# Performance work log

Hardware: AMD Instinct MI355X
Metric: run time of the kernel (lower is better)

## Reference

```python
"""Hybrid bidirectional encoder layer (parallel gated branches), applied to two request groups with shared weights.

Per layer:  h = RMSNorm(x);  z = h @ W_in  (one combined projection, columns partitioned among
  Fourier groups, Fourier SiLU gate, neighbourhood-attention q/k/v, NA SiLU gate, memory-attention q,
  memory SiLU gate, and the three per-channel merge gates).
  branch F : Re(FFT2 over (positions, group channels)) per channel group, * silu(gate), -> D_MODEL
  branch NA: 2-D neighbourhood attention over the token grid (window min(8,ROWS) x 16, clamped),
             learned per-head relative-position bias, * silu(gate), -> D_MODEL
  branch CA: cross-attention into 256 memory tokens, * silu(gate), -> D_MODEL
  merged = sum_b sigmoid(g_b) * branch_b ;  x = x + merged @ W_out
After DEPTH layers: final RMSNorm.

Inputs : x_prompt (BATCH, SEQ, D_MODEL), x_sample (DEC_BATCH, DEC_SEQ, D_MODEL),
         mem_prompt (BATCH, 256, D_MODEL), mem_sample (DEC_BATCH, 256, D_MODEL), weights.
Outputs: (y_prompt (BATCH, SEQ, D_MODEL), y_sample (DEC_BATCH, DEC_SEQ, D_MODEL)).
"""
import jax, jax.numpy as jnp
from jax import lax
import numpy as np

D_MODEL = 1024
BATCH = 8
SEQ = 8192
DEPTH = 1
DEC_BATCH = 16
DEC_SEQ = 4096

GRID_W = 64
N_MEM = 256
F_GROUPS = 4
F_GROUP_DIM = 96
F_WIDTH = F_GROUPS * F_GROUP_DIM
NA_HEADS = 6
NA_HEAD_DIM = 64
NA_WIDTH = NA_HEADS * NA_HEAD_DIM
CA_HEADS = 4
CA_HEAD_DIM = 64
CA_WIDTH = CA_HEADS * CA_HEAD_DIM
NA_KH_MAX = 8
NA_KW = 16
NA_QBLK = 16
NA_KBLK = 32
N_BRANCH = 3
IN_SPLITS = (F_WIDTH, F_WIDTH, 3 * NA_WIDTH, NA_WIDTH, CA_WIDTH, CA_WIDTH, N_BRANCH * D_MODEL)
IN_WIDTH = F_WIDTH * 2 + NA_WIDTH * 4 + CA_WIDTH * 2 + N_BRANCH * D_MODEL
EPS = 1e-6
NEG = -1e30


def rmsnorm(x, g):
    xf = x.astype(jnp.float32)
    y = xf * lax.rsqrt(jnp.mean(xf * xf, axis=-1, keepdims=True) + EPS)
    return (y * g.astype(jnp.float32)).astype(x.dtype)


def fourier_mix(u):
    B, S, _ = u.shape
    ug = u.reshape(B, S, F_GROUPS, F_GROUP_DIM).astype(jnp.float32)
    yr = jnp.fft.fft2(ug, axes=(1, 3), norm="ortho").real
    return yr.reshape(B, S, F_WIDTH).astype(u.dtype)


def na_indices(rows):
    kh = min(NA_KH_MAX, rows)
    r = np.arange(rows)
    rs = np.clip(r - kh // 2, 0, rows - kh)
    row_idx = rs[:, None] + np.arange(kh)[None, :]
    dr = row_idx - r[:, None] + (NA_KH_MAX - 1)
    nj = GRID_W // NA_QBLK
    j = np.arange(nj)
    c0 = np.clip(j * NA_QBLK - NA_KW // 2, 0, GRID_W - NA_KBLK)
    col_idx = c0[:, None] + np.arange(NA_KBLK)[None, :]
    c = j[:, None] * NA_QBLK + np.arange(NA_QBLK)[None, :]
    cs = np.clip(c - NA_KW // 2, 0, GRID_W - NA_KW)
    rel = col_idx[:, None, :] - cs[:, :, None]
    valid = (rel >= 0) & (rel < NA_KW)
    dc = np.clip(col_idx[:, None, :] - c[:, :, None] + (NA_KW - 1), 0, 2 * NA_KW - 2)
    return row_idx, dr, col_idx, valid, dc


def neighborhood_attention(q, k, v, rpb):
    B, S, H, Dh = q.shape
    rows = S // GRID_W
    row_idx, dr, col_idx, valid, dc = na_indices(rows)
    nj = GRID_W // NA_QBLK
    qb = q.reshape(B, rows, nj, NA_QBLK, H, Dh)
    ridx = row_idx[:, None, :, None]
    cidx = col_idx[None, :, None, :]
    kg = k.reshape(B, rows, GRID_W, H, Dh)[:, ridx, cidx]
    vg = v.reshape(B, rows, GRID_W, H, Dh)[:, ridx, cidx]
    s = jnp.einsum('brjqhd,brjkwhd->bhrjqkw', qb, kg).astype(jnp.float32) * (Dh ** -0.5)
    bias = rpb.astype(jnp.float32)[:, dr[:, None, None, :, None], dc[None, :, :, None, :]]
    mask = jnp.asarray(valid)[None, :, :, None, :]
    s = jnp.where(mask, s + bias[None], NEG)
    sh = s.shape
    p = jax.nn.softmax(s.reshape(sh[:5] + (sh[5] * sh[6],)), axis=-1).reshape(sh)
    o = jnp.einsum('bhrjqkw,brjkwhd->brjqhd', p.astype(v.dtype), vg)
    return o.reshape(B, S, H * Dh)


def memory_attention(q, k, v):
    B, S, H, Dh = q.shape
    s = jnp.einsum('bshd,bmhd->bhsm', q, k).astype(jnp.float32) * (Dh ** -0.5)
    p = jax.nn.softmax(s, axis=-1).astype(v.dtype)
    return jnp.einsum('bhsm,bmhd->bshd', p, v).reshape(B, S, H * Dh)


def hybrid_layer(x, mem, g_norm, w_in, rpb, g_mem, w_mem_kv, w_f_out, w_na_out, w_ca_out, w_out):
    B, S, D = x.shape
    h = rmsnorm(x, g_norm)
    z = h @ w_in
    cuts = [int(c) for c in np.cumsum(IN_SPLITS)[:-1]]
    u_f, gate_f, qkv_na, gate_na, q_ca, gate_ca, g_merge = jnp.split(z, cuts, axis=-1)
    y_f = (fourier_mix(u_f) * jax.nn.silu(gate_f)) @ w_f_out
    qkv = qkv_na.reshape(B, S, 3, NA_HEADS, NA_HEAD_DIM)
    o_na = neighborhood_attention(qkv[:, :, 0], qkv[:, :, 1], qkv[:, :, 2], rpb)
    y_na = (o_na * jax.nn.silu(gate_na)) @ w_na_out
    M = mem.shape[1]
    kv = (rmsnorm(mem, g_mem) @ w_mem_kv).reshape(B, M, 2, CA_HEADS, CA_HEAD_DIM)
    o_ca = memory_attention(q_ca.reshape(B, S, CA_HEADS, CA_HEAD_DIM), kv[:, :, 0], kv[:, :, 1])
    y_ca = (o_ca * jax.nn.silu(gate_ca)) @ w_ca_out
    gm = jax.nn.sigmoid(g_merge).reshape(B, S, N_BRANCH, D)
    merged = gm[:, :, 0] * y_f + gm[:, :, 1] * y_na + gm[:, :, 2] * y_ca
    return x + merged @ w_out


def trunk(x, mem, g_norm, w_in, na_rpb, g_mem, w_mem_kv, w_f_out, w_na_out, w_ca_out, w_out, g_final):
    for l in range(DEPTH):
        x = hybrid_layer(x, mem, g_norm[l], w_in[l], na_rpb[l], g_mem[l], w_mem_kv[l],
                         w_f_out[l], w_na_out[l], w_ca_out[l], w_out[l])
    return rmsnorm(x, g_final)


def setup_inputs(seed: int = 0) -> dict:
    key = jax.random.key(seed)
    ks = jax.random.split(key, 16)
    f32 = jnp.float32
    nrm = lambda k, shape, s: jax.random.normal(k, shape, f32) * s
    return {
        "x_prompt": nrm(ks[0], (BATCH, SEQ, D_MODEL), 1.0),
        "x_sample": nrm(ks[1], (DEC_BATCH, DEC_SEQ, D_MODEL), 1.0),
        "mem_prompt": nrm(ks[2], (BATCH, N_MEM, D_MODEL), 1.0),
        "mem_sample": nrm(ks[3], (DEC_BATCH, N_MEM, D_MODEL), 1.0),
        "g_norm": 1.0 + nrm(ks[4], (DEPTH, D_MODEL), 0.02),
        "w_in": nrm(ks[5], (DEPTH, D_MODEL, IN_WIDTH), D_MODEL ** -0.5),
        "na_rpb": nrm(ks[6], (DEPTH, NA_HEADS, 2 * NA_KH_MAX - 1, 2 * NA_KW - 1), 0.1),
        "g_mem": 1.0 + nrm(ks[7], (DEPTH, D_MODEL), 0.02),
        "w_mem_kv": nrm(ks[8], (DEPTH, D_MODEL, 2 * CA_WIDTH), D_MODEL ** -0.5),
        "w_f_out": nrm(ks[9], (DEPTH, F_WIDTH, D_MODEL), F_WIDTH ** -0.5),
        "w_na_out": nrm(ks[10], (DEPTH, NA_WIDTH, D_MODEL), NA_WIDTH ** -0.5),
        "w_ca_out": nrm(ks[11], (DEPTH, CA_WIDTH, D_MODEL), CA_WIDTH ** -0.5),
        "w_out": nrm(ks[12], (DEPTH, D_MODEL, D_MODEL), D_MODEL ** -0.5),
        "g_final": 1.0 + nrm(ks[13], (D_MODEL,), 0.02),
    }


def reference(x_prompt, x_sample, mem_prompt, mem_sample, g_norm, w_in, na_rpb, g_mem, w_mem_kv,
              w_f_out, w_na_out, w_ca_out, w_out, g_final):
    y_prompt = trunk(x_prompt, mem_prompt, g_norm, w_in, na_rpb, g_mem, w_mem_kv,
                     w_f_out, w_na_out, w_ca_out, w_out, g_final)
    y_sample = trunk(x_sample, mem_sample, g_norm, w_in, na_rpb, g_mem, w_mem_kv,
                     w_f_out, w_na_out, w_ca_out, w_out, g_final)
    return (y_prompt, y_sample)
```

## Files before the change

### kernel.hip

```cpp
#include <hip/hip_runtime.h>
#include <hip/hip_cooperative_groups.h>
#include <cstdio>
#include <cstdint>
namespace cg = cooperative_groups;

#ifndef MK_N_LAUNCHES
#define MK_N_LAUNCHES 1
#endif

#define LAS __attribute__((address_space(3)))
#define GAS __attribute__((address_space(1)))
typedef unsigned short bf16_t;
typedef short bf16x8 __attribute__((ext_vector_type(8)));
typedef short s16x4 __attribute__((ext_vector_type(4)));
typedef float f32x4 __attribute__((ext_vector_type(4)));
typedef unsigned u32x4 __attribute__((ext_vector_type(4)));
typedef unsigned u32x2 __attribute__((ext_vector_type(2)));

constexpr int D = 1024, T = 131072, TP = 65536, NZ = 2816, NIN = 5888, NMEMROWS = 6144;
constexpr int C_UF = 0, C_GF = 384, C_Q = 768, C_K = 1152, C_V = 1536, C_GNA = 1920, C_QCA = 2304, C_GCA = 2560;
constexpr float EPS = 1e-6f;
constexpr int NPHASES = 7;
constexpr int LDS_BYTES = 153600;
constexpr int NTHREADS = 512;
// ... 40 lines not shown
__device__ __forceinline__ bf16x8 cat4(s16x4 a, s16x4 b) { return __builtin_shufflevector(a, b, 0, 1, 2, 3, 4, 5, 6, 7); }
__device__ __forceinline__ s16x4 tr_read(LAS unsigned char* p) { return __builtin_amdgcn_ds_read_tr16_b64_v4i16((LAS s16x4*)p); }
__device__ __forceinline__ bf16x8 pack8(f32x4 a, f32x4 b) {
    u32x4 p; p.x = cvt_pk_bf16(a[0], a[1]); p.y = cvt_pk_bf16(a[2], a[3]); p.z = cvt_pk_bf16(b[0], b[1]); p.w = cvt_pk_bf16(b[2], b[3]);
    return __builtin_bit_cast(bf16x8, p);
}

namespace pg8 {
constexpr int BM = 256, BK = 64, HALF = 128, HTB = HALF * BK * 2, STAGE_BYTES = 8 * HTB, NXCD = 8, WGM = 8;
__device__ __forceinline__ int lds_byte(int r, int c) { const int st = (r >> 4) * 2 + (c >> 5), rr = r & 15, cc = c & 31, ob = rr * 64 + cc * 2; return st * 1024 + (ob ^ (((ob >> 9) & 1) << 5)); }
__device__ __forceinline__ void stage_rc(int b, int& R, int& C) { const int st = b / 1024, sb = b % 1024, swz = sb ^ (((sb >> 9) & 1) << 5); R = (st >> 1) * 16 + swz / 64; C = (st & 1) * 32 + (swz % 64) / 2; }
__device__ __forceinline__ int perm32(int rho) { const int n = rho >> 4, i = rho & 15; return 8 * (i >> 2) + 4 * n + (i & 3); }

struct Unit { int pm, pn; };
struct StaticOrder {
    int nM, nN, nwg, G, c;
    __device__ void init(int M, int N, int G_, int c_) { nM = M / BM; nN = N / BM; nwg = nM * nN; G = G_; c = c_; }
    __device__ bool next(int i, Unit& u) const {
        const long L = (long)i * G + c; if (L >= nwg) return false;
        int wgid = (int)L; { const int q = nwg / NXCD, r = nwg % NXCD, xcd = wgid % NXCD, off = wgid / NXCD; wgid = (xcd < r ? xcd * (q + 1) : r * (q + 1) + (xcd - r) * q) + off; }
        const int nig = WGM * nN, gid = wgid / nig, fm = gid * WGM, gsz = (nM - fm) < WGM ? (nM - fm) : WGM;
        u.pm = fm + ((wgid % nig) % gsz); u.pn = (wgid % nig) / gsz; return true;
    }
};
struct Seg { const char* A; const char* B; unsigned lda, ldb; int nt, kind, pm, pn; };

template <int NSEG, class Epi, class Stream>
__device__ __forceinline__ void gemm_stream(LAS unsigned char* lds, const Stream& S, const Epi& E) {
    const int tid = threadIdx.x, wid = __builtin_amdgcn_readfirstlane(tid >> 6), lane = tid & 63, wr = wid >> 2, wc = wid & 3, fr = lane & 15, fq = lane >> 4;
    unsigned Ra0, Rb0, Cc0;
    { int R, C; stage_rc(tid * 16, R, C); Ra0 = (unsigned)R; Rb0 = (unsigned)(Epi::PERM ? ((R & ~31) + perm32(R & 31)) : R); Cc0 = (unsigned)C * 2u; }
    const size_t kstep = (size_t)(BK * 2);
    const unsigned ldsw = (unsigned)wid * 1024u;
    const int aoff = lds_byte(wr * 64 + fr, fq * 8), boff = lds_byte(wc * 32 + fr, fq * 8);
// ... 103 lines not shown
                    *(u32x4*)(rowp + bj * 128) = w; } }
    }
};

struct MergeStream {
    pg8::StaticOrder so; const char *hb, *z1, *win, *wfo, *wna, *wca;
    template <int KK> __device__ __forceinline__ bool seg(int ui, pg8::Seg& s) const { pg8::Unit u; constexpr int k = KK; if (!so.next(ui, u)) return false;
        s.kind = k; s.pm = u.pm; s.pn = u.pn;
        if (k < 3) { s.A = hb + (size_t)u.pm * 256 * (D * 2); s.lda = D * 2; s.B = win + (size_t)(NZ + k * D + u.pn * 256) * (D * 2); s.ldb = D * 2; s.nt = 16; }
        else { s.lda = NZ * 2; const char* a = z1 + (size_t)u.pm * 256 * (NZ * 2);
            if (k == 3) { s.A = a + C_GF * 2; s.B = wfo + (size_t)u.pn * 256 * (384 * 2); s.ldb = 384 * 2; s.nt = 6; }
            else if (k == 4) { s.A = a + C_GNA * 2; s.B = wna + (size_t)u.pn * 256 * (384 * 2); s.ldb = 384 * 2; s.nt = 6; }
            else { s.A = a + C_GCA * 2; s.B = wca + (size_t)u.pn * 256 * (256 * 2); s.ldb = 256 * 2; s.nt = 4; } }
        return true; }
};
struct EpiMerge {
    static constexpr bool PERM = true;
    unsigned char* stash; bf16_t* O;
    template <int KK> static constexpr bool zero_after() { return KK < 3 || KK == 5; }
    template <int KK> __device__ __forceinline__ void run(f32x4 (&acc)[2][2][4][2], const pg8::Seg& u, int wr, int wc, int fr, int fq, int tid) const {
        constexpr int k = KK;
        GAS unsigned char* sbase = (GAS unsigned char*)stash + (size_t)tid * 16; asm volatile("" : "+v"(sbase));
        if constexpr (k < 3) {
            GAS u32x4* st = (GAS u32x4*)(sbase + (size_t)k * 16 * 8192);
#pragma unroll
            for (int ai = 0; ai < 2; ++ai)
#pragma unroll
                for (int bj = 0; bj < 2; ++bj)
#pragma unroll
                    for (int m = 0; m < 4; ++m) { const f32x4 v0 = acc[ai][bj][m][0], v1 = acc[ai][bj][m][1]; u32x4 w;
                        w.x = cvt_pk_bf16(sigmoidf_(v0[0]), sigmoidf_(v0[1])); w.y = cvt_pk_bf16(sigmoidf_(v0[2]), sigmoidf_(v0[3]));
                        w.z = cvt_pk_bf16(sigmoidf_(v1[0]), sigmoidf_(v1[1])); w.w = cvt_pk_bf16(sigmoidf_(v1[2]), sigmoidf_(v1[3]));
                        st[((ai * 2 + bj) * 4 + m) * 512] = w; }
        } else if constexpr (k < 5) {
            const GAS u32x4* sa = (const GAS u32x4*)(sbase + (size_t)(k - 3) * 16 * 8192); const GAS u32x4* sb = (const GAS u32x4*)(sbase + (size_t)(k - 2) * 16 * 8192);
#pragma unroll
            for (int ai = 0; ai < 2; ++ai)
#pragma unroll
                for (int bj = 0; bj < 2; ++bj) {
#pragma unroll
                    for (int m = 0; m < 4; ++m) { const int j16 = (ai * 2 + bj) * 4 + m; const u32x4 a = sa[j16 * 512], b = sb[j16 * 512];
                        f32x4& v0 = acc[ai][bj][m][0]; f32x4& v1 = acc[ai][bj][m][1];
                        v0[0] *= bf_lo(a.x) * __builtin_amdgcn_rcpf(bf_lo(b.x)); v0[1] *= bf_hi(a.x) * __builtin_amdgcn_rcpf(bf_hi(b.x));
                        v0[2] *= bf_lo(a.y) * __builtin_amdgcn_rcpf(bf_lo(b.y)); v0[3] *= bf_hi(a.y) * __builtin_amdgcn_rcpf(bf_hi(b.y));
                        v1[0] *= bf_lo(a.z) * __builtin_amdgcn_rcpf(bf_lo(b.z)); v1[1] *= bf_hi(a.z) * __builtin_amdgcn_rcpf(bf_hi(b.z));
                        v1[2] *= bf_lo(a.w) * __builtin_amdgcn_rcpf(bf_lo(b.w)); v1[3] *= bf_hi(a.w) * __builtin_amdgcn_rcpf(bf_hi(b.w));
                        asm volatile("" : "+v"(acc[ai][bj][m][0]), "+v"(acc[ai][bj][m][1]));
                        if (m & 1) asm volatile("" ::: "memory"); } }
        } else {
            const GAS u32x4* sa = (const GAS u32x4*)(sbase + (size_t)2 * 16 * 8192);
            const int row0 = u.pm * 256 + wr * 64 + fr, col0 = u.pn * 256 + wc * 32 + 8 * fq;
#pragma unroll
            for (int ai = 0; ai < 2; ++ai)
#pragma unroll
                for (int m = 0; m < 4; ++m) { bf16_t* rowp = O + (size_t)(row0 + ai * 128 + m * 16) * D + col0;
#pragma unroll
                    for (int bj = 0; bj < 2; ++bj) { const int j16 = (ai * 2 + bj) * 4 + m; const u32x4 a = sa[j16 * 512]; const f32x4 v0 = acc[ai][bj][m][0], v1 = acc[ai][bj][m][1];
                        u32x4 w; w.x = cvt_pk_bf16(v0[0] * bf_lo(a.x), v0[1] * bf_hi(a.x)); w.y = cvt_pk_bf16(v0[2] * bf_lo(a.y), v0[3] * bf_hi(a.y));
                        w.z = cvt_pk_bf16(v1[0] * bf_lo(a.z), v1[1] * bf_hi(a.z)); w.w = cvt_pk_bf16(v1[2] * bf_lo(a.w), v1[3] * bf_hi(a.w));
                        *(u32x4*)(rowp + bj * 128) = w; } }
        }
    }
};
struct EpiResid {
    static constexpr bool PERM = false;
    const float *xp, *xs; float* out; float* rowss;
    template <int KK> static constexpr bool zero_after() { return true; }
    template <int KK> __device__ __forceinline__ void run(f32x4 (&acc)[2][2][4][2], const pg8::Seg& u, int wr, int wc, int fr, int fq, int) const {
        const int row0 = u.pm * 256 + wr * 64 + fr, col0 = u.pn * 256 + wc * 32 + 4 * fq;
#pragma unroll
        for (int ai = 0; ai < 2; ++ai)
#pragma unroll
            for (int m = 0; m < 4; ++m) { const int r = row0 + ai * 128 + m * 16;
                const float* xr = (r < TP ? xp + (size_t)r * D : xs + (size_t)(r - TP) * D) + col0; float* orow = out + (size_t)r * D + col0; float ss = 0.f;
#pragma unroll
                for (int bj = 0; bj < 2; ++bj)
#pragma unroll
                    for (int n = 0; n < 2; ++n) { const f32x4 xv = *(const f32x4*)(xr + bj * 128 + n * 16); const f32x4 y = xv + acc[ai][bj][m][n];
                        ss += (y[0] * y[0] + y[1] * y[1]) + (y[2] * y[2] + y[3] * y[3]); *(f32x4*)(orow + bj * 128 + n * 16) = y; }
                ss += __shfl_xor(ss, 16); ss += __shfl_xor(ss, 32);
                if (fq == 0) rowss[(size_t)r * 16 + u.pn * 4 + wc] = ss;
                asm volatile("" ::: "memory"); }
    }
};

__device__ __forceinline__ void p0_transpose_item(const float* W, int K, int N, bf16_t* WT, LAS float* scr, int item, int lane) {
    const int nblk = N / 32, kb = item / nblk, nb = item % nblk, k0 = 64 * kb, n0 = 32 * nb;
#pragma unroll 8
    for (int i = 0; i < 32; ++i) { const int kk = 2 * i + (lane >> 5); scr[kk * 33 + (lane & 31)] = W[(size_t)(k0 + kk) * N + n0 + (lane & 31)]; }
    asm volatile("s_waitcnt lgkmcnt(0)" ::: "memory");
    const int c = lane & 7;
#pragma unroll
    for (int j = 0; j < 4; ++j) { const int n = (lane >> 3) + 8 * j; const LAS float* s = scr + (8 * c) * 33 + n;
        u32x4 o; o.x = cvt_pk_bf16(s[0 * 33], s[1 * 33]); o.y = cvt_pk_bf16(s[2 * 33], s[3 * 33]); o.z = cvt_pk_bf16(s[4 * 33], s[5 * 33]); o.w = cvt_pk_bf16(s[6 * 33], s[7 * 33]);
        *(u32x4*)(WT + (size_t)(n0 + n) * K + k0 + 8 * c) = o; }
    asm volatile("s_waitcnt lgkmcnt(0)" ::: "memory");
}
// ... 2 lines not shown
    f32x4 v[4]; float s = 0.f;
#pragma unroll
    for (int j = 0; j < 4; ++j) { v[j] = xr[64 * j]; s += (v[j][0] * v[j][0] + v[j][1] * v[j][1]) + (v[j][2] * v[j][2] + v[j][3] * v[j][3]); }
    const float rstd = 1.0f / sqrtf(wave_sum(s) * (1.0f / D) + EPS);
    u32x2* o8 = (u32x2*)orow + lane;
#pragma unroll
    for (int j = 0; j < 4; ++j) { const f32x4 gv = gr[64 * j]; u32x2 w; w.x = cvt_pk_bf16(v[j][0] * rstd * gv[0], v[j][1] * rstd * gv[1]); w.y = cvt_pk_bf16(v[j][2] * rstd * gv[2], v[j][3] * rstd * gv[3]); o8[64 * j] = w; }
}
__device__ __forceinline__ unsigned short f2bf(float f) { return (unsigned short)(cvt_pk_bf16(f, 0.f) & 0xffffu); }
__device__ __forceinline__ float cosrev(float x) { return __builtin_amdgcn_cosf(x); }
__device__ __forceinline__ float sinrev(float x) { return __builtin_amdgcn_sinf(x); }

__device__ __forceinline__ unsigned kv_off(int key, int chunk) { return (unsigned)(key * 128 + ((chunk ^ (key & 7)) << 4)); }
template <bool NA>
__device__ __forceinline__ void attn16(LAS unsigned char* Kimg, LAS unsigned char* Vimg, const LAS float* rpbs, int kbase, int kstride, const bf16_t* qrow  ,
                                       bf16_t* gate_out  , int fr, int fq, int lane,
                                       int qcol, int c0, int drbase  ) {
    bf16x8 qf[2];
#pragma unroll
    for (int ks = 0; ks < 2; ++ks) qf[ks] = *(const bf16x8*)(qrow + 32 * ks + 8 * fq);
    f32x4 sacc[16];
#pragma unroll
    for (int kb = 0; kb < 16; ++kb) {
        const int key = kbase + (kb >> 1) * kstride + (kb & 1) * 16 + fr;
        f32x4 a = (f32x4){0.f, 0.f, 0.f, 0.f};
#pragma unroll
        for (int ks = 0; ks < 2; ++ks) { const bf16x8 kf = *(const LAS bf16x8*)(Kimg + kv_off(key, 4 * ks + fq)); a = mfma16(kf, qf[ks], a); }
        sacc[kb] = a;
    }
    const float L2E = 1.4426950408889634f * 0.125f;
    float mx = -3.0e38f;
// ... 22 lines not shown
    const int q4 = (lane & 15) >> 2, p4 = lane & 3;
    f32x4 oacc[4];
#pragma unroll
    for (int db = 0; db < 4; ++db) oacc[db] = (f32x4){0.f, 0.f, 0.f, 0.f};
#pragma unroll
    for (int s = 0; s < 8; ++s) {
        const int key0 = kbase + s * kstride + 4 * fq + q4, key1 = key0 + 16;
#pragma unroll
        for (int db = 0; db < 4; ++db) {
            const s16x4 v0 = tr_read(Vimg + kv_off(key0, 2 * db + (p4 >> 1)) + 8 * (p4 & 1));
            const s16x4 v1 = tr_read(Vimg + kv_off(key1, 2 * db + (p4 >> 1)) + 8 * (p4 & 1));
            oacc[db] = mfma16(cat4(v0, v1), pf[s], oacc[db]);
        }
    }
#pragma unroll
    for (int db = 0; db < 4; ++db) { u32x2* gp = (u32x2*)(gate_out + 16 * db + 4 * fq); const u32x2 gv = *gp; u32x2 w;
        w.x = cvt_pk_bf16(oacc[db][0] * inv * siluf_(bf_lo(gv.x)), oacc[db][1] * inv * siluf_(bf_hi(gv.x)));
        w.y = cvt_pk_bf16(oacc[db][2] * inv * siluf_(bf_lo(gv.y)), oacc[db][3] * inv * siluf_(bf_hi(gv.y)));
        *gp = w; }
}

__global__ void __launch_bounds__(NTHREADS) mk_fwd(Args a) {
    extern __shared__ __attribute__((aligned(16))) unsigned char lds_raw[];
    LAS unsigned char* lds = (LAS unsigned char*)lds_raw;
    cg::grid_group grid = cg::this_grid();
    const int tid = threadIdx.x, lane = tid & 63, wid = __builtin_amdgcn_readfirstlane(tid >> 6), fr = lane & 15, fq = lane >> 4;
    const int G = gridDim.x, blk = blockIdx.x;
    unsigned char* ws = a.ws; unsigned char* ob = (unsigned char*)a.out;
    bf16_t* z1 = (bf16_t*)(ws + WS_Z1); bf16_t* merged = (bf16_t*)(ws + WS_MERGED);
    bf16_t* WinT = (bf16_t*)(ws + WS_WIN); bf16_t* WkvT = (bf16_t*)(ws + WS_WKV); bf16_t* WfoT = (bf16_t*)(ws + WS_WFO); bf16_t* WnaT = (bf16_t*)(ws + WS_WNA);
    bf16_t* WcaT = (bf16_t*)(ws + WS_WCA); bf16_t* WoutT = (bf16_t*)(ws + WS_WOUT); bf16_t* kvmem = (bf16_t*)(ws + WS_KVMEM); bf16_t* memn = (bf16_t*)(ws + WS_MEMN);
    float* rowss = (float*)(ws + WS_ROWSS);
    bf16_t* tab64 = (bf16_t*)(ws + WS_TAB64); bf16_t* tab128 = (bf16_t*)(ws + WS_TAB128); bf16_t* tabC = (bf16_t*)(ws + WS_TABC);
    bf16_t* hb = (bf16_t*)(ob + OUT_HB); bf16_t* T2 = (bf16_t*)(ob + OUT_T2);
    const int lo = a.ph_lo, hi = a.ph_hi;
#ifndef SKIPMASK
#define SKIPMASK 0
#endif
#define IN(k) (!((SKIPMASK >> (k)) & 1) && lo <= (k) && (k) < hi)
#define SEAM(k) do { if (IN(k) && IN((k) + 1)) grid.sync(); } while (0)

    if (IN(0)) {
        LAS float* scr = (LAS float*)(lds + wid * 16384);
        const int gw = blk * 8 + wid, NGW = G * 8;
        constexpr int I_IN = 16 * (NIN / 32), I_KV = 16 * 16, I_FO = 6 * 32, I_NA = 6 * 32, I_CA = 4 * 32, I_OUT = 16 * 32;
        constexpr int NITEMS = I_IN + I_KV + I_FO + I_NA + I_CA + I_OUT;
        for (int it = gw; it < NITEMS; it += NGW) {
            int r = it;
            if (r < I_IN) { p0_transpose_item(a.w_in, D, NIN, WinT, scr, r, lane); continue; } r -= I_IN;
            if (r < I_KV) { p0_transpose_item(a.w_kv, D, 512, WkvT, scr, r, lane); continue; } r -= I_KV;
            if (r < I_FO) { p0_transpose_item(a.w_fo, 384, D, WfoT, scr, r, lane); continue; } r -= I_FO;
            if (r < I_NA) { p0_transpose_item(a.w_na, 384, D, WnaT, scr, r, lane); continue; } r -= I_NA;
            if (r < I_CA) { p0_transpose_item(a.w_ca, 256, D, WcaT, scr, r, lane); continue; } r -= I_CA;
            p0_transpose_item(a.w_out, D, D, WoutT, scr, r, lane);
        }
        for (int m = gw; m < T; m += NGW) rms_row_to_bf16(m < TP ? a.xp + (size_t)m * D : a.xs + (size_t)(m - TP) * D, a.g_norm, hb + (size_t)m * D, lane);
        for (int m = gw; m < NMEMROWS; m += NGW) rms_row_to_bf16(m < 2048 ? a.memp + (size_t)m * D : a.mems + (size_t)(m - 2048) * D, a.g_mem, memn + (size_t)m * D, lane);
        const int gt = blk * NTHREADS + tid, NT = G * NTHREADS;
        for (int i = gt; i < 64 * 64; i += NT) { const int k = i >> 6, n = i & 63; const float f = (float)((k * n) & 63) * (1.0f / 64.0f); const float c = cosrev(f), s = sinrev(f);
            tab64[i] = f2bf(c); tab64[4096 + i] = f2bf(-s); tab64[8192 + i] = f2bf(s); }
        for (int i = gt; i < 128 * 128; i += NT) { const int k = i >> 7, n = i & 127; const float f = (float)((k * n) & 127) * (1.0f / 128.0f); const float c = cosrev(f), s = sinrev(f);
            tab128[i] = f2bf(c); tab128[16384 + i] = f2bf(-s); tab128[32768 + i] = f2bf(s); }
        for (int i = gt; i < 96 * 96; i += NT) { const int l = i / 96, kap = i % 96; const int s = kap >> 5, g = (kap & 31) >> 3, j = kap & 7; const int m = 32 * s + 16 * (j >> 2) + 4 * g + (j & 3);
            const float f = (float)((m * l) % 96) * (1.0f / 96.0f); tabC[i] = f2bf(cosrev(f)); tabC[9216 + i] = f2bf(sinrev(f)); }
    }
    SEAM(0);

    if (IN(1)) {
        { PlainStream S; S.so.init(T, NZ, G, blk); S.A = (const char*)hb; S.B = (const char*)WinT; S.lda = D * 2; S.ldb = D * 2; S.nt = 16;
          EpiStoreBf16 E{z1, NZ}; pg8::gemm_stream<1>(lds, S, E); }
        { PlainStream S; S.so.init(NMEMROWS, 512, G, blk); S.A = (const char*)memn; S.B = (const char*)WkvT; S.lda = D * 2; S.ldb = D * 2; S.nt = 16;
          EpiStoreBf16 E{kvmem, 512}; pg8::gemm_stream<1>(lds, S, E); }
    }
    SEAM(1);

    if (IN(2)) {
        {
            LAS unsigned char* Kimg = lds; LAS unsigned char* Vimg = lds + 576 * 128; LAS float* rpbs = (LAS float*)(lds + 2 * 576 * 128);
            constexpr int NITEMS = 6144;
            for (int it = blk; it < NITEMS; it += G) {
                int q, band, h, R;
                if (it < 3072) { h = it % 6; const int t2 = it / 6; band = t2 & 63; q = t2 >> 6; R = 128; }
                else { const int i2 = it - 3072; h = i2 % 6; const int t2 = i2 / 6; band = t2 & 31; q = 8 + (t2 >> 5); R = 64; }
                const int sb = seq_base(q), r0 = 2 * band, rb = min(max(r0 - 4, 0), R - 8);
                __syncthreads();
                for (int c = tid; c < 576 * 8; c += NTHREADS) { const int key = c >> 3, ch = c & 7, lr = key >> 6, col = key & 63; const int row = min(rb + lr, R - 1);
                    const bf16_t* src = z1 + (size_t)(sb + row * 64 + col) * NZ + h * 64 + ch * 8;
                    *(LAS u32x4*)(Kimg + kv_off(key, ch)) = *(const u32x4*)(src + C_K); *(LAS u32x4*)(Vimg + kv_off(key, ch)) = *(const u32x4*)(src + C_V); }
                for (int c = tid; c < 465; c += NTHREADS) rpbs[c] = a.rpb[h * 465 + c];
                __syncthreads();
                const int r = r0 + (wid >> 2), j = wid & 3, rs = min(max(r - 4, 0), R - 8), c0 = min(max(16 * j - 8, 0), 32);
                bf16_t* trow = z1 + (size_t)(sb + r * 64 + 16 * j + fr) * NZ;
                attn16<true>(Kimg, Vimg, rpbs, (rs - rb) * 64 + c0, 64, trow + C_Q + h * 64, trow + C_GNA + h * 64, fr, fq, lane, 16 * j + fr, c0, rs - r + 7);
            }
        }
        {
            LAS unsigned char* Kimg = lds; LAS unsigned char* Vimg = lds + 256 * 128;
            constexpr int NITEMS = 512;
            for (int it = blk; it < NITEMS; it += G) {
                int q, h, ck;
                if (it < 256) { ck = it & 7; h = (it >> 3) & 3; q = it >> 5; } else { const int i2 = it - 256; ck = i2 & 3; h = (i2 >> 2) & 3; q = 8 + (i2 >> 4); }
                const int tok0 = seq_base(q) + ck * 1024;
                __syncthreads();
                for (int c = tid; c < 256 * 8; c += NTHREADS) { const int key = c >> 3, ch = c & 7; const bf16_t* src = kvmem + (size_t)(q * 256 + key) * 512 + h * 64 + ch * 8;
                    *(LAS u32x4*)(Kimg + kv_off(key, ch)) = *(const u32x4*)(src); *(LAS u32x4*)(Vimg + kv_off(key, ch)) = *(const u32x4*)(src + 256); }
                __syncthreads();
                for (int i = 0; i < 8; ++i) { bf16_t* trow = z1 + (size_t)(tok0 + (wid * 8 + i) * 16 + fr) * NZ;
                    attn16<false>(Kimg, Vimg, nullptr, 0, 32, trow + C_QCA + h * 64, trow + C_GCA + h * 64, fr, fq, lane, 0, 0, 0); }
            }
        }
        {
            constexpr int US = 784;
            constexpr int NITEMS = 2048;
            bf16x8 af[8][2];
#pragma unroll
            for (int mb = 0; mb < 8; ++mb)
#pragma unroll
                for (int ks = 0; ks < 2; ++ks) af[mb][ks] = *(const bf16x8*)(tab64 + (mb >> 2) * 4096 + ((mb & 3) * 16 + fr) * 64 + 32 * ks + 8 * fq);
            const int q4 = (lane & 15) >> 2, p4 = lane & 3;
            for (int it = blk; it < NITEMS; it += G) {
                int q, n2, N2, S;
                if (it < 1024) { q = it >> 7; n2 = it & 127; N2 = 128; S = 8192; } else { const int i2 = it - 1024; q = 8 + (i2 >> 6); n2 = i2 & 63; N2 = 64; S = 4096; }
                const int sb = seq_base(q);
                __syncthreads();
                for (int c = tid; c < 64 * 48; c += NTHREADS) { const int n1 = c / 48, ch = c % 48;
// ... 11 lines not shown
                    for (int mb = 0; mb < 8; ++mb) { f32x4 v = (f32x4){0.f, 0.f, 0.f, 0.f}; v = mfma16(af[mb][0], bfr[0], v); v = mfma16(af[mb][1], bfr[1], v); acc[mb] = v; }
                    const int ch = 16 * c + fr, grp = ch / 96, mm = ch - grp * 96;
#pragma unroll
                    for (int mb = 0; mb < 4; ++mb)
#pragma unroll
                        for (int i = 0; i < 4; ++i) { const int k1 = mb * 16 + 4 * fq + i; const float f = (float)((n2 * k1) & (S - 1)) * invS; const float cs = cosrev(f), sn = sinrev(f);
                            const float tr = acc[mb][i], ti = acc[mb + 4][i]; bf16_t* dst = T2 + (size_t)(sb + k1 * N2 + n2) * 768 + grp * 192 + mm;
                            dst[0] = f2bf(tr * cs + ti * sn); dst[96] = f2bf(ti * cs - tr * sn); }
                }
            }
        }
    }
    SEAM(2);

    if (IN(3)) {
        constexpr int TS = 400;
        constexpr int NITEMS = 4096;
        const int q4 = (lane & 15) >> 2, p4 = lane & 3;
        for (int it = blk; it < NITEMS; it += G) {
            const bool big = it < 2048;
            int q, k1, grp, kb2, N2, S; LAS unsigned char* tile;
            if (big) { grp = it & 3; k1 = (it >> 2) & 63; q = it >> 8; N2 = 128; S = 8192; kb2 = wid; tile = lds; }
            else { const int i2 = it - 2048; const int gp = i2 & 1; k1 = (i2 >> 1) & 63; q = 8 + (i2 >> 7); N2 = 64; S = 4096; kb2 = wid & 3; grp = 2 * gp + (wid >> 2); tile = lds + (wid >> 2) * 64 * TS; }
            const int sb = seq_base(q);
            __syncthreads();
            if (big) { for (int c = tid; c < 128 * 24; c += NTHREADS) { const int n2 = c / 24, ch = c % 24;
                    *(LAS u32x4*)(lds + n2 * TS + ch * 16) = *(const u32x4*)(T2 + (size_t)(sb + k1 * 128 + n2) * 768 + grp * 192 + ch * 8); } }
            else { const int gp = (it - 2048) & 1; for (int c = tid; c < 128 * 24; c += NTHREADS) { const int rr = c / 24, ch = c % 24, tt = rr >> 6, n2 = rr & 63;
                    *(LAS u32x4*)(lds + rr * TS + ch * 16) = *(const u32x4*)(T2 + (size_t)(sb + k1 * 64 + n2) * 768 + (2 * gp + tt) * 192 + ch * 8); } }
            __syncthreads();
            const bf16_t* tab = big ? tab128 : tab64; const int tsz = N2 * N2; const int nks = N2 / 32;
            f32x4 zr[6], zi[6];
#pragma unroll
// ... 10 lines not shown
                    zr[cb] = mfma16(trf, wre, zr[cb]); zr[cb] = mfma16(tif, wni, zr[cb]);
                    zi[cb] = mfma16(tif, wre, zi[cb]); zi[cb] = mfma16(trf, wim, zi[cb]);
                }
            }
            bf16x8 zfr[3], zfi[3];
#pragma unroll
            for (int s = 0; s < 3; ++s) { zfr[s] = pack8(zr[2 * s], zr[2 * s + 1]); zfi[s] = pack8(zi[2 * s], zi[2 * s + 1]); }
            const float scale = 1.0f / sqrtf((float)S * 96.0f);
            bf16_t* trow = z1 + (size_t)(sb + k1 + 64 * (16 * kb2 + fr)) * NZ + C_GF + grp * 96 + 4 * fq;
#pragma unroll
            for (int lb = 0; lb < 6; ++lb) {
                f32x4 y = (f32x4){0.f, 0.f, 0.f, 0.f};
#pragma unroll
                for (int s = 0; s < 3; ++s) { const bf16_t* cp = tabC + (16 * lb + fr) * 96 + 32 * s + 8 * fq;
                    y = mfma16(*(const bf16x8*)cp, zfr[s], y); y = mfma16(*(const bf16x8*)(cp + 9216), zfi[s], y); }
                u32x2* gp2 = (u32x2*)(trow + 16 * lb); const u32x2 gv = *gp2; u32x2 w;
                w.x = cvt_pk_bf16(y[0] * scale * siluf_(bf_lo(gv.x)), y[1] * scale * siluf_(bf_hi(gv.x)));
                w.y = cvt_pk_bf16(y[2] * scale * siluf_(bf_lo(gv.y)), y[3] * scale * siluf_(bf_hi(gv.y)));
                *gp2 = w;
            }
        }
    }
    SEAM(3);

    if (IN(4)) {
        MergeStream S; S.so.init(T, D, G, blk); S.hb = (const char*)hb; S.z1 = (const char*)z1; S.win = (const char*)WinT; S.wfo = (const char*)WfoT; S.wna = (const char*)WnaT; S.wca = (const char*)WcaT;
        EpiMerge E{ob + OUT_T2 + (size_t)blk * (3 * 16 * 8192), merged};
        pg8::gemm_stream<6>(lds, S, E);
    }
    SEAM(4);

    if (IN(5)) {
        PlainStream S; S.so.init(T, D, G, blk); S.A = (const char*)merged; S.B = (const char*)WoutT; S.lda = D * 2; S.ldb = D * 2; S.nt = 16;
        EpiResid E{a.xp, a.xs, a.out, rowss};
        pg8::gemm_stream<1>(lds, S, E);
    }
    SEAM(5);

    if (IN(6)) {
        const int gw = blk * 8 + wid, NGW = G * 8;
        for (int m = gw; m < T; m += NGW) {
            float s = lane < 16 ? rowss[(size_t)m * 16 + lane] : 0.f;
            s = wave_sum(s);
            const float rstd = 1.0f / sqrtf(s * (1.0f / D) + EPS);
            f32x4* yr = (f32x4*)(a.out + (size_t)m * D) + lane; const f32x4* gr = (const f32x4*)a.g_final + lane;
#pragma unroll
            for (int j = 0; j < 4; ++j) { const f32x4 v = yr[64 * j], gv = gr[64 * j]; yr[64 * j] = v * rstd * gv; }
        }
    }
}

extern "C" void kernel_launch(void* const* d_in, const int* in_sizes, int n_in, void* d_out, int out_size, void* d_ws, size_t ws_size, hipStream_t stream) {
    static int grid = 0;
    if (grid == 0) {
// ... 24 lines not shown
```

Measured before the change: 3.658 ms.

## Restructure merge-gate stash to fp16 running ratios and batch epilogue loads

The merge GEMM epilogue now stores the sigmoid gates in fp16 rather than bf16. Each later gate segment rewrites the previous slot as the ratio of the two gates, so the branch epilogues read one stash entry per element instead of two and need no reciprocal. Stash loads are batched into register arrays ahead of use, and the residual epilogue preloads all x values before its stores. REPMASK-controlled repetition hooks are also added for profiling; they are inactive by default. The cost is higher register pressure and a different rounding path through the fp16 ratios.

```diff
diff --git a/kernel.hip b/kernel.hip
--- a/kernel.hip
+++ b/kernel.hip
@@ -78,10 +78,11 @@
 
 struct Unit { int pm, pn; };
 struct StaticOrder {
-    int nM, nN, nwg, G, c;
-    __device__ void init(int M, int N, int G_, int c_) { nM = M / BM; nN = N / BM; nwg = nM * nN; G = G_; c = c_; }
+    int nM, nN, nwg, G, c, rep;
+    __device__ void init(int M, int N, int G_, int c_, int rep_ = 1) { nM = M / BM; nN = N / BM; nwg = nM * nN; G = G_; c = c_; rep = rep_; }
     __device__ bool next(int i, Unit& u) const {
-        const long L = (long)i * G + c; if (L >= nwg) return false;
+        long L = (long)i * G + c; if (L >= (long)nwg * rep) return false;
+        L %= nwg;
         int wgid = (int)L; { const int q = nwg / NXCD, r = nwg % NXCD, xcd = wgid % NXCD, off = wgid / NXCD; wgid = (xcd < r ? xcd * (q + 1) : r * (q + 1) + (xcd - r) * q) + off; }
         const int nig = WGM * nN, gid = wgid / nig, fm = gid * WGM, gsz = (nM - fm) < WGM ? (nM - fm) : WGM;
         u.pm = fm + ((wgid % nig) % gsz); u.pn = (wgid % nig) / gsz; return true;
@@ -215,6 +216,9 @@
             else { s.A = a + C_GCA * 2; s.B = wca + (size_t)u.pn * 256 * (256 * 2); s.ldb = 256 * 2; s.nt = 4; } }
         return true; }
 };
+typedef _Float16 f16v2 __attribute__((ext_vector_type(2)));
+__device__ __forceinline__ unsigned pk_h2(float lo, float hi) { const f32x2 v = {lo, hi}; return __builtin_bit_cast(unsigned, __builtin_convertvector(v, f16v2)); }
+__device__ __forceinline__ f32x2 un_h2(unsigned w) { return __builtin_convertvector(__builtin_bit_cast(f16v2, w), f32x2); }
 struct EpiMerge {
     static constexpr bool PERM = true;
     unsigned char* stash; bf16_t* O;
@@ -222,43 +226,54 @@
     template <int KK> __device__ __forceinline__ void run(f32x4 (&acc)[2][2][4][2], const pg8::Seg& u, int wr, int wc, int fr, int fq, int tid) const {
         constexpr int k = KK;
         GAS unsigned char* sbase = (GAS unsigned char*)stash + (size_t)tid * 16; asm volatile("" : "+v"(sbase));
-        if constexpr (k < 3) {
-            GAS u32x4* st = (GAS u32x4*)(sbase + (size_t)k * 16 * 8192);
-#pragma unroll
-            for (int ai = 0; ai < 2; ++ai)
-#pragma unroll
-                for (int bj = 0; bj < 2; ++bj)
-#pragma unroll
-                    for (int m = 0; m < 4; ++m) { const f32x4 v0 = acc[ai][bj][m][0], v1 = acc[ai][bj][m][1]; u32x4 w;
-                        w.x = cvt_pk_bf16(sigmoidf_(v0[0]), sigmoidf_(v0[1])); w.y = cvt_pk_bf16(sigmoidf_(v0[2]), sigmoidf_(v0[3]));
-                        w.z = cvt_pk_bf16(sigmoidf_(v1[0]), sigmoidf_(v1[1])); w.w = cvt_pk_bf16(sigmoidf_(v1[2]), sigmoidf_(v1[3]));
-                        st[((ai * 2 + bj) * 4 + m) * 512] = w; }
+        if constexpr (k == 0) {
+            GAS u32x4* st = (GAS u32x4*)(sbase);
+#pragma unroll
+            for (int j = 0; j < 16; ++j) { const f32x4 v0 = acc[j >> 3][(j >> 2) & 1][j & 3][0], v1 = acc[j >> 3][(j >> 2) & 1][j & 3][1]; u32x4 w;
+                w.x = pk_h2(sigmoidf_(v0[0]), sigmoidf_(v0[1])); w.y = pk_h2(sigmoidf_(v0[2]), sigmoidf_(v0[3]));
+                w.z = pk_h2(sigmoidf_(v1[0]), sigmoidf_(v1[1])); w.w = pk_h2(sigmoidf_(v1[2]), sigmoidf_(v1[3]));
+                st[j * 512] = w; }
+        } else if constexpr (k < 3) {
+            GAS u32x4* sp = (GAS u32x4*)(sbase + (size_t)(k - 1) * 16 * 8192); GAS u32x4* sc = (GAS u32x4*)(sbase + (size_t)k * 16 * 8192);
+#pragma unroll
+            for (int hb_ = 0; hb_ < 2; ++hb_) {
+            u32x4 p[8];
+#pragma unroll
+            for (int j = 0; j < 8; ++j) p[j] = sp[(hb_ * 8 + j) * 512];
+#pragma unroll
+            for (int jj = 0; jj < 8; ++jj) { const int j = hb_ * 8 + jj; const f32x4 v0 = acc[j >> 3][(j >> 2) & 1][j & 3][0], v1 = acc[j >> 3][(j >> 2) & 1][j & 3][1];
+                float sg[8]; sg[0] = sigmoidf_(v0[0]); sg[1] = sigmoidf_(v0[1]); sg[2] = sigmoidf_(v0[2]); sg[3] = sigmoidf_(v0[3]); sg[4] = sigmoidf_(v1[0]); sg[5] = sigmoidf_(v1[1]); sg[6] = sigmoidf_(v1[2]); sg[7] = sigmoidf_(v1[3]);
+                const f32x2 p0 = un_h2(p[jj].x), p1 = un_h2(p[jj].y), p2 = un_h2(p[jj].z), p3 = un_h2(p[jj].w);
+                u32x4 w, r; w.x = pk_h2(sg[0], sg[1]); w.y = pk_h2(sg[2], sg[3]); w.z = pk_h2(sg[4], sg[5]); w.w = pk_h2(sg[6], sg[7]);
+                r.x = pk_h2(p0[0] * __builtin_amdgcn_rcpf(sg[0]), p0[1] * __builtin_amdgcn_rcpf(sg[1])); r.y = pk_h2(p1[0] * __builtin_amdgcn_rcpf(sg[2]), p1[1] * __builtin_amdgcn_rcpf(sg[3]));
+                r.z = pk_h2(p2[0] * __builtin_amdgcn_rcpf(sg[4]), p2[1] * __builtin_amdgcn_rcpf(sg[5])); r.w = pk_h2(p3[0] * __builtin_amdgcn_rcpf(sg[6]), p3[1] * __builtin_amdgcn_rcpf(sg[7]));
+                sp[j * 512] = r; sc[j * 512] = w; }
+            asm volatile("" ::: "memory"); }
         } else if constexpr (k < 5) {
-            const GAS u32x4* sa = (const GAS u32x4*)(sbase + (size_t)(k - 3) * 16 * 8192); const GAS u32x4* sb = (const GAS u32x4*)(sbase + (size_t)(k - 2) * 16 * 8192);
-#pragma unroll
-            for (int ai = 0; ai < 2; ++ai)
-#pragma unroll
-                for (int bj = 0; bj < 2; ++bj) {
-#pragma unroll
-                    for (int m = 0; m < 4; ++m) { const int j16 = (ai * 2 + bj) * 4 + m; const u32x4 a = sa[j16 * 512], b = sb[j16 * 512];
-                        f32x4& v0 = acc[ai][bj][m][0]; f32x4& v1 = acc[ai][bj][m][1];
-                        v0[0] *= bf_lo(a.x) * __builtin_amdgcn_rcpf(bf_lo(b.x)); v0[1] *= bf_hi(a.x) * __builtin_amdgcn_rcpf(bf_hi(b.x));
-                        v0[2] *= bf_lo(a.y) * __builtin_amdgcn_rcpf(bf_lo(b.y)); v0[3] *= bf_hi(a.y) * __builtin_amdgcn_rcpf(bf_hi(b.y));
-                        v1[0] *= bf_lo(a.z) * __builtin_amdgcn_rcpf(bf_lo(b.z)); v1[1] *= bf_hi(a.z) * __builtin_amdgcn_rcpf(bf_hi(b.z));
-                        v1[2] *= bf_lo(a.w) * __builtin_amdgcn_rcpf(bf_lo(b.w)); v1[3] *= bf_hi(a.w) * __builtin_amdgcn_rcpf(bf_hi(b.w));
-                        asm volatile("" : "+v"(acc[ai][bj][m][0]), "+v"(acc[ai][bj][m][1]));
-                        if (m & 1) asm volatile("" ::: "memory"); } }
+            const GAS u32x4* sa = (const GAS u32x4*)(sbase + (size_t)(k - 3) * 16 * 8192);
+            u32x4 p[16];
+#pragma unroll
+            for (int j = 0; j < 16; ++j) p[j] = sa[j * 512];
+#pragma unroll
+            for (int j = 0; j < 16; ++j) { f32x4& v0 = acc[j >> 3][(j >> 2) & 1][j & 3][0]; f32x4& v1 = acc[j >> 3][(j >> 2) & 1][j & 3][1];
+                const f32x2 p0 = un_h2(p[j].x), p1 = un_h2(p[j].y), p2 = un_h2(p[j].z), p3 = un_h2(p[j].w);
+                v0[0] *= p0[0]; v0[1] *= p0[1]; v0[2] *= p1[0]; v0[3] *= p1[1]; v1[0] *= p2[0]; v1[1] *= p2[1]; v1[2] *= p3[0]; v1[3] *= p3[1];
+                asm volatile("" : "+v"(v0), "+v"(v1)); }
         } else {
             const GAS u32x4* sa = (const GAS u32x4*)(sbase + (size_t)2 * 16 * 8192);
             const int row0 = u.pm * 256 + wr * 64 + fr, col0 = u.pn * 256 + wc * 32 + 8 * fq;
+            u32x4 p[16];
+#pragma unroll
+            for (int j = 0; j < 16; ++j) p[j] = sa[j * 512];
 #pragma unroll
             for (int ai = 0; ai < 2; ++ai)
 #pragma unroll
                 for (int m = 0; m < 4; ++m) { bf16_t* rowp = O + (size_t)(row0 + ai * 128 + m * 16) * D + col0;
 #pragma unroll
-                    for (int bj = 0; bj < 2; ++bj) { const int j16 = (ai * 2 + bj) * 4 + m; const u32x4 a = sa[j16 * 512]; const f32x4 v0 = acc[ai][bj][m][0], v1 = acc[ai][bj][m][1];
-                        u32x4 w; w.x = cvt_pk_bf16(v0[0] * bf_lo(a.x), v0[1] * bf_hi(a.x)); w.y = cvt_pk_bf16(v0[2] * bf_lo(a.y), v0[3] * bf_hi(a.y));
-                        w.z = cvt_pk_bf16(v1[0] * bf_lo(a.z), v1[1] * bf_hi(a.z)); w.w = cvt_pk_bf16(v1[2] * bf_lo(a.w), v1[3] * bf_hi(a.w));
+                    for (int bj = 0; bj < 2; ++bj) { const int j16 = (ai * 2 + bj) * 4 + m; const f32x4 v0 = acc[ai][bj][m][0], v1 = acc[ai][bj][m][1];
+                        const f32x2 p0 = un_h2(p[j16].x), p1 = un_h2(p[j16].y), p2 = un_h2(p[j16].z), p3 = un_h2(p[j16].w);
+                        u32x4 w; w.x = cvt_pk_bf16(v0[0] * p0[0], v0[1] * p0[1]); w.y = cvt_pk_bf16(v0[2] * p1[0], v0[3] * p1[1]);
+                        w.z = cvt_pk_bf16(v1[0] * p2[0], v1[1] * p2[1]); w.w = cvt_pk_bf16(v1[2] * p3[0], v1[3] * p3[1]);
                         *(u32x4*)(rowp + bj * 128) = w; } }
         }
     }
@@ -270,18 +285,24 @@
     template <int KK> __device__ __forceinline__ void run(f32x4 (&acc)[2][2][4][2], const pg8::Seg& u, int wr, int wc, int fr, int fq, int) const {
         const int row0 = u.pm * 256 + wr * 64 + fr, col0 = u.pn * 256 + wc * 32 + 4 * fq;
 #pragma unroll
-        for (int ai = 0; ai < 2; ++ai)
-#pragma unroll
-            for (int m = 0; m < 4; ++m) { const int r = row0 + ai * 128 + m * 16;
-                const float* xr = (r < TP ? xp + (size_t)r * D : xs + (size_t)(r - TP) * D) + col0; float* orow = out + (size_t)r * D + col0; float ss = 0.f;
+        for (int ai = 0; ai < 2; ++ai) {
+            f32x4 xv[4][4];
+#pragma unroll
+            for (int m = 0; m < 4; ++m) { const int r = row0 + ai * 128 + m * 16; const float* xr = (r < TP ? xp + (size_t)r * D : xs + (size_t)(r - TP) * D) + col0;
 #pragma unroll
                 for (int bj = 0; bj < 2; ++bj)
 #pragma unroll
-                    for (int n = 0; n < 2; ++n) { const f32x4 xv = *(const f32x4*)(xr + bj * 128 + n * 16); const f32x4 y = xv + acc[ai][bj][m][n];
+                    for (int n = 0; n < 2; ++n) xv[m][bj * 2 + n] = *(const f32x4*)(xr + bj * 128 + n * 16); }
+#pragma unroll
+            for (int m = 0; m < 4; ++m) { const int r = row0 + ai * 128 + m * 16; float* orow = out + (size_t)r * D + col0; float ss = 0.f;
+#pragma unroll
+                for (int bj = 0; bj < 2; ++bj)
+#pragma unroll
+                    for (int n = 0; n < 2; ++n) { const f32x4 y = xv[m][bj * 2 + n] + acc[ai][bj][m][n];
                         ss += (y[0] * y[0] + y[1] * y[1]) + (y[2] * y[2] + y[3] * y[3]); *(f32x4*)(orow + bj * 128 + n * 16) = y; }
                 ss += __shfl_xor(ss, 16); ss += __shfl_xor(ss, 32);
-                if (fq == 0) rowss[(size_t)r * 16 + u.pn * 4 + wc] = ss;
-                asm volatile("" ::: "memory"); }
+                if (fq == 0) rowss[(size_t)r * 16 + u.pn * 4 + wc] = ss; }
+            asm volatile("" ::: "memory"); }
     }
 };
 
@@ -314,7 +335,7 @@
 __device__ __forceinline__ unsigned kv_off(int key, int chunk) { return (unsigned)(key * 128 + ((chunk ^ (key & 7)) << 4)); }
 template <bool NA>
 __device__ __forceinline__ void attn16(LAS unsigned char* Kimg, LAS unsigned char* Vimg, const LAS float* rpbs, int kbase, int kstride, const bf16_t* qrow  ,
-                                       bf16_t* gate_out  , int fr, int fq, int lane,
+                                       const bf16_t* gate_in  , bf16_t* gate_out  , int fr, int fq, int lane,
                                        int qcol, int c0, int drbase  ) {
     bf16x8 qf[2];
 #pragma unroll
@@ -367,7 +388,7 @@
         }
     }
 #pragma unroll
-    for (int db = 0; db < 4; ++db) { u32x2* gp = (u32x2*)(gate_out + 16 * db + 4 * fq); const u32x2 gv = *gp; u32x2 w;
+    for (int db = 0; db < 4; ++db) { u32x2* gp = (u32x2*)(gate_out + 16 * db + 4 * fq); const u32x2 gv = *(const u32x2*)(gate_in + 16 * db + 4 * fq); u32x2 w;
         w.x = cvt_pk_bf16(oacc[db][0] * inv * siluf_(bf_lo(gv.x)), oacc[db][1] * inv * siluf_(bf_hi(gv.x)));
         w.y = cvt_pk_bf16(oacc[db][2] * inv * siluf_(bf_lo(gv.y)), oacc[db][3] * inv * siluf_(bf_hi(gv.y)));
         *gp = w; }
@@ -377,8 +398,9 @@
     extern __shared__ __attribute__((aligned(16))) unsigned char lds_raw[];
     LAS unsigned char* lds = (LAS unsigned char*)lds_raw;
     cg::grid_group grid = cg::this_grid();
-    const int tid = threadIdx.x, lane = tid & 63, wid = __builtin_amdgcn_readfirstlane(tid >> 6), fr = lane & 15, fq = lane >> 4;
+    const int wid = __builtin_amdgcn_readfirstlane((int)threadIdx.x >> 6);
     const int G = gridDim.x, blk = blockIdx.x;
+#define PHASE_LANES const int tid = threadIdx.x, lane = tid & 63, fr = lane & 15, fq = lane >> 4; (void)tid; (void)lane; (void)fr; (void)fq
     unsigned char* ws = a.ws; unsigned char* ob = (unsigned char*)a.out;
     bf16_t* z1 = (bf16_t*)(ws + WS_Z1); bf16_t* merged = (bf16_t*)(ws + WS_MERGED);
     bf16_t* WinT = (bf16_t*)(ws + WS_WIN); bf16_t* WkvT = (bf16_t*)(ws + WS_WKV); bf16_t* WfoT = (bf16_t*)(ws + WS_WFO); bf16_t* WnaT = (bf16_t*)(ws + WS_WNA);
@@ -391,9 +413,14 @@
 #define SKIPMASK 0
 #endif
 #define IN(k) (!((SKIPMASK >> (k)) & 1) && lo <= (k) && (k) < hi)
+#ifndef REPMASK
+#define REPMASK 0
+#endif
+#define REPS(k) (1 + ((REPMASK >> (k)) & 1))
 #define SEAM(k) do { if (IN(k) && IN((k) + 1)) grid.sync(); } while (0)
 
-    if (IN(0)) {
+    if (IN(0)) for (int rep_ = 0; rep_ < REPS(0); ++rep_) {
+        PHASE_LANES;
         LAS float* scr = (LAS float*)(lds + wid * 16384);
         const int gw = blk * 8 + wid, NGW = G * 8;
         constexpr int I_IN = 16 * (NIN / 32), I_KV = 16 * 16, I_FO = 6 * 32, I_NA = 6 * 32, I_CA = 4 * 32, I_OUT = 16 * 32;
@@ -420,7 +447,7 @@
     SEAM(0);
 
     if (IN(1)) {
-        { PlainStream S; S.so.init(T, NZ, G, blk); S.A = (const char*)hb; S.B = (const char*)WinT; S.lda = D * 2; S.ldb = D * 2; S.nt = 16;
+        { PlainStream S; S.so.init(T, NZ, G, blk, REPS(1)); S.A = (const char*)hb; S.B = (const char*)WinT; S.lda = D * 2; S.ldb = D * 2; S.nt = 16;
           EpiStoreBf16 E{z1, NZ}; pg8::gemm_stream<1>(lds, S, E); }
         { PlainStream S; S.so.init(NMEMROWS, 512, G, blk); S.A = (const char*)memn; S.B = (const char*)WkvT; S.lda = D * 2; S.ldb = D * 2; S.nt = 16;
           EpiStoreBf16 E{kvmem, 512}; pg8::gemm_stream<1>(lds, S, E); }
@@ -428,9 +455,11 @@
     SEAM(1);
 
     if (IN(2)) {
+        PHASE_LANES;
         {
             LAS unsigned char* Kimg = lds; LAS unsigned char* Vimg = lds + 576 * 128; LAS float* rpbs = (LAS float*)(lds + 2 * 576 * 128);
             constexpr int NITEMS = 6144;
+            for (int rep_ = REPS(8) - 1; rep_ >= 0; --rep_)
             for (int it = blk; it < NITEMS; it += G) {
                 int q, band, h, R;
                 if (it < 3072) { h = it % 6; const int t2 = it / 6; band = t2 & 63; q = t2 >> 6; R = 128; }
@@ -444,12 +473,14 @@
                 __syncthreads();
                 const int r = r0 + (wid >> 2), j = wid & 3, rs = min(max(r - 4, 0), R - 8), c0 = min(max(16 * j - 8, 0), 32);
                 bf16_t* trow = z1 + (size_t)(sb + r * 64 + 16 * j + fr) * NZ;
-                attn16<true>(Kimg, Vimg, rpbs, (rs - rb) * 64 + c0, 64, trow + C_Q + h * 64, trow + C_GNA + h * 64, fr, fq, lane, 16 * j + fr, c0, rs - r + 7);
+                bf16_t* orow = rep_ ? merged + (size_t)(sb + r * 64 + 16 * j + fr) * D + h * 64 : trow + C_GNA + h * 64;
+                attn16<true>(Kimg, Vimg, rpbs, (rs - rb) * 64 + c0, 64, trow + C_Q + h * 64, trow + C_GNA + h * 64, orow, fr, fq, lane, 16 * j + fr, c0, rs - r + 7);
             }
         }
         {
             LAS unsigned char* Kimg = lds; LAS unsigned char* Vimg = lds + 256 * 128;
             constexpr int NITEMS = 512;
+            for (int rep_ = REPS(9) - 1; rep_ >= 0; --rep_)
             for (int it = blk; it < NITEMS; it += G) {
                 int q, h, ck;
                 if (it < 256) { ck = it & 7; h = (it >> 3) & 3; q = it >> 5; } else { const int i2 = it - 256; ck = i2 & 3; h = (i2 >> 2) & 3; q = 8 + (i2 >> 4); }
@@ -459,9 +490,11 @@
                     *(LAS u32x4*)(Kimg + kv_off(key, ch)) = *(const u32x4*)(src); *(LAS u32x4*)(Vimg + kv_off(key, ch)) = *(const u32x4*)(src + 256); }
                 __syncthreads();
                 for (int i = 0; i < 8; ++i) { bf16_t* trow = z1 + (size_t)(tok0 + (wid * 8 + i) * 16 + fr) * NZ;
-                    attn16<false>(Kimg, Vimg, nullptr, 0, 32, trow + C_QCA + h * 64, trow + C_GCA + h * 64, fr, fq, lane, 0, 0, 0); }
+                    bf16_t* orow = rep_ ? merged + (size_t)(tok0 + (wid * 8 + i) * 16 + fr) * D + 512 + h * 64 : trow + C_GCA + h * 64;
+                    attn16<false>(Kimg, Vimg, nullptr, 0, 32, trow + C_QCA + h * 64, trow + C_GCA + h * 64, orow, fr, fq, lane, 0, 0, 0); }
             }
         }
+        for (int rep_ = 0; rep_ < REPS(7); ++rep_)
         {
             constexpr int US = 784;
             constexpr int NITEMS = 2048;
@@ -503,9 +536,11 @@
     SEAM(2);
 
     if (IN(3)) {
+        PHASE_LANES;
         constexpr int TS = 400;
         constexpr int NITEMS = 4096;
         const int q4 = (lane & 15) >> 2, p4 = lane & 3;
+        for (int rep_ = REPS(10) - 1; rep_ >= 0; --rep_)
         for (int it = blk; it < NITEMS; it += G) {
             const bool big = it < 2048;
             int q, k1, grp, kb2, N2, S; LAS unsigned char* tile;
@@ -546,7 +581,7 @@
 #pragma unroll
                 for (int s = 0; s < 3; ++s) { const bf16_t* cp = tabC + (16 * lb + fr) * 96 + 32 * s + 8 * fq;
                     y = mfma16(*(const bf16x8*)cp, zfr[s], y); y = mfma16(*(const bf16x8*)(cp + 9216), zfi[s], y); }
-                u32x2* gp2 = (u32x2*)(trow + 16 * lb); const u32x2 gv = *gp2; u32x2 w;
+                u32x2* gp2 = rep_ ? (u32x2*)(merged + (size_t)(sb + k1 + 64 * (16 * kb2 + fr)) * D + grp * 96 + 4 * fq + 16 * lb) : (u32x2*)(trow + 16 * lb); const u32x2 gv = *(const u32x2*)(trow + 16 * lb); u32x2 w;
                 w.x = cvt_pk_bf16(y[0] * scale * siluf_(bf_lo(gv.x)), y[1] * scale * siluf_(bf_hi(gv.x)));
                 w.y = cvt_pk_bf16(y[2] * scale * siluf_(bf_lo(gv.y)), y[3] * scale * siluf_(bf_hi(gv.y)));
                 *gp2 = w;
@@ -556,20 +591,21 @@
     SEAM(3);
 
     if (IN(4)) {
-        MergeStream S; S.so.init(T, D, G, blk); S.hb = (const char*)hb; S.z1 = (const char*)z1; S.win = (const char*)WinT; S.wfo = (const char*)WfoT; S.wna = (const char*)WnaT; S.wca = (const char*)WcaT;
+        MergeStream S; S.so.init(T, D, G, blk, REPS(4)); S.hb = (const char*)hb; S.z1 = (const char*)z1; S.win = (const char*)WinT; S.wfo = (const char*)WfoT; S.wna = (const char*)WnaT; S.wca = (const char*)WcaT;
         EpiMerge E{ob + OUT_T2 + (size_t)blk * (3 * 16 * 8192), merged};
         pg8::gemm_stream<6>(lds, S, E);
     }
     SEAM(4);
 
     if (IN(5)) {
-        PlainStream S; S.so.init(T, D, G, blk); S.A = (const char*)merged; S.B = (const char*)WoutT; S.lda = D * 2; S.ldb = D * 2; S.nt = 16;
+        PlainStream S; S.so.init(T, D, G, blk, REPS(5)); S.A = (const char*)merged; S.B = (const char*)WoutT; S.lda = D * 2; S.ldb = D * 2; S.nt = 16;
         EpiResid E{a.xp, a.xs, a.out, rowss};
         pg8::gemm_stream<1>(lds, S, E);
     }
     SEAM(5);
 
     if (IN(6)) {
+        PHASE_LANES;
         const int gw = blk * 8 + wid, NGW = G * 8;
         for (int m = gw; m < T; m += NGW) {
             float s = lane < 16 ? rowss[(size_t)m * 16 + lane] : 0.f;
```

Result: faster. 3.512 ms (-4.0%).
